# Kernel tuning notes

Measured on AMD Instinct MI355X. Metric: run time of the kernel, lower is better.

Reference implementation:

```python
"""Hybrid chunk-causal streaming-encoder trunk: DEPTH post-norm (DeepNorm) layers.

Each layer has two adaLN-modulated sub-layers.
  1. Token mixing: the modulated stream h feeds ONE combined input projection whose
     columns are split among three parallel head groups and the branch gates:
       A  differential attention (4 heads, two softmax maps per head, learned lambda,
          block-causal chunk mask, no positional encoding)
       B  forgetting attention (4 heads, FoX cumulative log-forget-gate logit bias,
          per-frame causal, no other positional encoding)
       C  multi-scale retention (4 heads, per-head decay, rotary angles,
          chunkwise-recurrent form, swish output gate)
     Each branch is projected to D_MODEL, merged with per-channel sigmoid gates
     (one per branch), then one output projection.
  2. Channel mixing: gated MLP with causal depthwise conv (width 3) before GELU.
  After each sub-layer: x <- LayerNorm(alpha * x + gate_c * sublayer(modulate(x, c))).
Inputs: x (BATCH, SEQ, D_MODEL) float32, c (BATCH, D_MODEL) float32, plus weights.
Output: (BATCH, SEQ, D_MODEL).
"""
import math
import jax, jax.numpy as jnp
from jax import lax
import numpy as np

D_MODEL = 1024
BATCH = 2
SEQ = 8192
DEPTH = 4

CHUNK = 64
QBLK = 128
A_HEADS = 4
A_DQK = 64
A_DV = 2 * A_DQK
B_HEADS = 4
B_DH = 128
C_HEADS = 4
C_DK = 128
C_DV = 256
ROPE_BASE = 10000.0
N_BRANCH = 3
D_FF = 2816
CONV_W = 3
LN_EPS = 1e-5
ALPHA = (2 * DEPTH) ** 0.25
BETA = (8 * DEPTH) ** -0.25

SPLITS = (A_HEADS * 2 * A_DQK, A_HEADS * 2 * A_DQK, A_HEADS * A_DV,
          B_HEADS * B_DH, B_HEADS * B_DH, B_HEADS * B_DH, B_HEADS,
          C_HEADS * C_DK, C_HEADS * C_DK, C_HEADS * C_DV, C_HEADS * C_DV,
          N_BRANCH * D_MODEL)
D_IN = int(sum(SPLITS))
SPLIT_IDX = tuple(int(v) for v in np.cumsum(SPLITS)[:-1])


def _layernorm(x, g, b):
    xf = x.astype(jnp.float32)
    mu = jnp.mean(xf, -1, keepdims=True)
    var = jnp.mean(jnp.square(xf - mu), -1, keepdims=True)
    return ((xf - mu) * lax.rsqrt(var + LN_EPS) * g + b).astype(x.dtype)


def _head_rmsnorm(o, g):
    of = o.astype(jnp.float32)
    of = of * lax.rsqrt(jnp.mean(jnp.square(of), -1, keepdims=True) + LN_EPS)
    return of * g.reshape(o.shape[2], o.shape[3])


def _head_groupnorm(o, g):
    of = o.astype(jnp.float32)
    mu = jnp.mean(of, -1, keepdims=True)
    var = jnp.mean(jnp.square(of - mu), -1, keepdims=True)
    return (of - mu) * lax.rsqrt(var + LN_EPS) * g.reshape(o.shape[2], o.shape[3])


def _query_blocks(t):
    t = t.reshape((t.shape[0], t.shape[1] // QBLK, QBLK) + t.shape[2:])
    return jnp.moveaxis(t, 1, 0)


def _merge_blocks(o):
    o = jnp.moveaxis(o, 0, 1)
    return o.reshape((o.shape[0], o.shape[1] * o.shape[2]) + o.shape[3:])


def _diff_attention(q, k, v, lam):
    S_ = q.shape[1]
    scale = A_DQK ** -0.5
    k_chunk = jnp.arange(S_) // CHUNK

    def block(args):
        qb, i = args
        s = jnp.einsum('bqhmd,bkhmd->bhmqk', qb, k).astype(jnp.float32) * scale
        q_chunk = (i * QBLK + jnp.arange(QBLK)) // CHUNK
        mask = k_chunk[None, :] <= q_chunk[:, None]
        p = jax.nn.softmax(jnp.where(mask, s, -jnp.inf), axis=-1)
        a = p[:, :, 0] - lam * p[:, :, 1]
        return jnp.einsum('bhqk,bkhe->bqhe', a.astype(v.dtype), v)

    o = lax.map(block, (_query_blocks(q), jnp.arange(S_ // QBLK)))
    return _merge_blocks(o)


def _forgetting_attention(q, k, v, log_f):
    S_ = q.shape[1]
    scale = B_DH ** -0.5
    F = jnp.cumsum(log_f, axis=1)
    Fk = jnp.transpose(F, (0, 2, 1))[:, :, None, :]
    pos = jnp.arange(S_)

    def block(args):
        qb, Fq, i = args
        s = jnp.einsum('bqhd,bkhd->bhqk', qb, k).astype(jnp.float32) * scale
        s = s + jnp.transpose(Fq, (0, 2, 1))[..., None] - Fk
        q_pos = i * QBLK + jnp.arange(QBLK)
        mask = pos[None, :] <= q_pos[:, None]
        p = jax.nn.softmax(jnp.where(mask, s, -jnp.inf), axis=-1)
        return jnp.einsum('bhqk,bkhd->bqhd', p.astype(v.dtype), v)

    o = lax.map(block, (_query_blocks(q), _query_blocks(F), jnp.arange(S_ // QBLK)))
    return _merge_blocks(o)


def _rotary(t, pos):
    half = t.shape[-1] // 2
    inv = 1.0 / (ROPE_BASE ** jnp.linspace(0.0, 1.0, half, dtype=jnp.float32))
    ang = pos.astype(jnp.float32)[:, None] * inv[None, :]
    cos, sin = jnp.cos(ang)[None, :, None, :], jnp.sin(ang)[None, :, None, :]
    tf = t.astype(jnp.float32)
    t1, t2 = tf[..., :half], tf[..., half:]
    return jnp.concatenate([t1 * cos - t2 * sin, t1 * sin + t2 * cos], axis=-1)


def _retention(q, k, v):
    B_, S_ = q.shape[0], q.shape[1]
    nc = S_ // CHUNK
    log_gamma = jnp.log(1.0 - 2.0 ** (-5.0 - jnp.arange(C_HEADS, dtype=jnp.float32)))
    pos = jnp.arange(S_)
    qc = _rotary(q, pos).reshape(B_, nc, CHUNK, C_HEADS, C_DK)
    kc = (_rotary(k, pos) * C_DK ** -0.5).reshape(B_, nc, CHUNK, C_HEADS, C_DK)
    vc = v.astype(jnp.float32).reshape(B_, nc, CHUNK, C_HEADS, C_DV)
    i = jnp.arange(CHUNK, dtype=jnp.float32)
    diff = i[:, None] - i[None, :]
    dmask = jnp.where(diff >= 0, jnp.exp(log_gamma[:, None, None] * jnp.maximum(diff, 0.0)), 0.0)
    s = jnp.einsum('bnihd,bnjhd->bnhij', qc, kc) * dmask
    inner = jnp.einsum('bnhij,bnjhe->bnihe', s, vc)
    q_dec = qc * jnp.exp(log_gamma[None, :] * (i[:, None] + 1.0))[:, :, None]
    k_dec = kc * jnp.exp(log_gamma[None, :] * (CHUNK - 1.0 - i[:, None]))[:, :, None]
    chunk_decay = jnp.exp(log_gamma * CHUNK)[None, :, None, None]

    def step(R, xs):
        qd, kd, vv = xs
        cross = jnp.einsum('bihd,bhde->bihe', qd, R)
        R = chunk_decay * R + jnp.einsum('bjhd,bjhe->bhde', kd, vv)
        return R, cross

    R0 = jnp.zeros((B_, C_HEADS, C_DK, C_DV), jnp.float32)
    _, cross = lax.scan(step, R0, (jnp.moveaxis(q_dec, 1, 0), jnp.moveaxis(k_dec, 1, 0),
                                   jnp.moveaxis(vc, 1, 0)))
    o = inner + jnp.moveaxis(cross, 0, 1)
    return o.reshape(B_, S_, C_HEADS, C_DV)


def _token_mixer(h, w_in, b_in, lam, lam_init, g_diff, g_ret, w_pa, w_pb, w_pc, w_out):
    B_, S_, _ = h.shape
    z = h @ w_in + b_in
    aq, ak, av, bq, bk, bv, bf, cq, ck, cv, cg, gates = jnp.split(z, SPLIT_IDX, axis=-1)
    ya = _diff_attention(aq.reshape(B_, S_, A_HEADS, 2, A_DQK), ak.reshape(B_, S_, A_HEADS, 2, A_DQK),
                         av.reshape(B_, S_, A_HEADS, A_DV), lam)
    ya = (_head_rmsnorm(ya, g_diff) * (1.0 - lam_init)).astype(h.dtype).reshape(B_, S_, -1)
    yb = _forgetting_attention(bq.reshape(B_, S_, B_HEADS, B_DH), bk.reshape(B_, S_, B_HEADS, B_DH),
                               bv.reshape(B_, S_, B_HEADS, B_DH),
                               jax.nn.log_sigmoid(bf.astype(jnp.float32)))
    yb = yb.reshape(B_, S_, -1)
    yc = _retention(cq.reshape(B_, S_, C_HEADS, C_DK), ck.reshape(B_, S_, C_HEADS, C_DK),
                    cv.reshape(B_, S_, C_HEADS, C_DV))
    yc = _head_groupnorm(yc, g_ret).astype(h.dtype).reshape(B_, S_, -1) * jax.nn.silu(cg)
    ga, gb, gc = jnp.split(jax.nn.sigmoid(gates), N_BRANCH, axis=-1)
    m = ga * (ya @ w_pa) + gb * (yb @ w_pb) + gc * (yc @ w_pc)
    return m @ w_out


def _conv_ffn(h, w_up, w_conv, b_conv, w_down):
    S_ = h.shape[1]
    u, g = jnp.split(h @ w_up, 2, axis=-1)
    up = jnp.pad(u, ((0, 0), (CONV_W - 1, 0), (0, 0)))
    conv = b_conv + up[:, 0:S_] * w_conv[0]
    for j in range(1, CONV_W):
        conv = conv + up[:, j:j + S_] * w_conv[j]
    return (jax.nn.gelu(conv, approximate=False) * g) @ w_down


def setup_inputs(seed: int = 0) -> dict:
    key = jax.random.key(seed)
    ks = jax.random.split(key, 24)
    nrm = lambda k, shape, s: jax.random.normal(k, shape, jnp.float32) * s
    D = D_MODEL
    return {
        "x": nrm(ks[0], (BATCH, SEQ, D), 1.0),
        "c": nrm(ks[1], (BATCH, D), 1.0),
        "w_ada": nrm(ks[2], (DEPTH, D, 6 * D), D ** -0.5),
        "b_ada": nrm(ks[3], (DEPTH, 6 * D), 0.02),
        "w_in": nrm(ks[4], (DEPTH, D, D_IN), D ** -0.5),
        "b_in": nrm(ks[5], (DEPTH, D_IN), 0.02),
        "lam_q1": nrm(ks[6], (DEPTH, A_DQK), 0.1),
        "lam_k1": nrm(ks[7], (DEPTH, A_DQK), 0.1),
        "lam_q2": nrm(ks[8], (DEPTH, A_DQK), 0.1),
        "lam_k2": nrm(ks[9], (DEPTH, A_DQK), 0.1),
        "g_diff": 1.0 + nrm(ks[10], (DEPTH, A_HEADS * A_DV), 0.02),
        "g_ret": 1.0 + nrm(ks[11], (DEPTH, C_HEADS * C_DV), 0.02),
        "w_pa": nrm(ks[12], (DEPTH, A_HEADS * A_DV, D), (A_HEADS * A_DV) ** -0.5),
        "w_pb": nrm(ks[13], (DEPTH, B_HEADS * B_DH, D), (B_HEADS * B_DH) ** -0.5),
        "w_pc": nrm(ks[14], (DEPTH, C_HEADS * C_DV, D), (C_HEADS * C_DV) ** -0.5),
        "w_out": nrm(ks[15], (DEPTH, D, D), BETA * D ** -0.5),
        "ln_g": 1.0 + nrm(ks[16], (DEPTH, 2, D), 0.02),
        "ln_b": nrm(ks[17], (DEPTH, 2, D), 0.02),
        "w_up": nrm(ks[18], (DEPTH, D, 2 * D_FF), D ** -0.5),
        "w_conv": nrm(ks[19], (DEPTH, CONV_W, D_FF), CONV_W ** -0.5),
        "b_conv": nrm(ks[20], (DEPTH, D_FF), 0.02),
        "w_down": nrm(ks[21], (DEPTH, D_FF, D), BETA * D_FF ** -0.5),
    }


def reference(x, c, w_ada, b_ada, w_in, b_in, lam_q1, lam_k1, lam_q2, lam_k2, g_diff, g_ret,
              w_pa, w_pb, w_pc, w_out, ln_g, ln_b, w_up, w_conv, b_conv, w_down):
    c_act = jax.nn.silu(c)
    for l in range(DEPTH):
        mod = c_act @ w_ada[l] + b_ada[l]
        sh1, sc1, gt1, sh2, sc2, gt2 = [m[:, None, :] for m in jnp.split(mod, 6, axis=-1)]
        lam_init = 0.8 - 0.6 * math.exp(-0.3 * l)
        lam = (jnp.exp(jnp.sum(lam_q1[l].astype(jnp.float32) * lam_k1[l].astype(jnp.float32)))
               - jnp.exp(jnp.sum(lam_q2[l].astype(jnp.float32) * lam_k2[l].astype(jnp.float32)))
               + lam_init)
        h = x * (1.0 + sc1) + sh1
        y = _token_mixer(h, w_in[l], b_in[l], lam, lam_init, g_diff[l], g_ret[l],
                         w_pa[l], w_pb[l], w_pc[l], w_out[l])
        x = _layernorm(ALPHA * x + gt1 * y, ln_g[l, 0], ln_b[l, 0])
        h = x * (1.0 + sc2) + sh2
        y = _conv_ffn(h, w_up[l], w_conv[l], b_conv[l], w_down[l])
        x = _layernorm(ALPHA * x + gt2 * y, ln_g[l, 1], ln_b[l, 1])
    return x
```

## Files before the change

kernel.hip:

```cpp
#include <hip/hip_runtime.h>
#include <hip/hip_cooperative_groups.h>
#include <cstdio>
#include <cstdint>
namespace cg = cooperative_groups;

typedef unsigned short bf16_t;
typedef short bf16x8 __attribute__((ext_vector_type(8)));
typedef float f32x4 __attribute__((ext_vector_type(4)));

constexpr int Dm = 1024, NB = 2, S = 8192, T = NB * S, DEPTH = 4, DFF = 2816, DIN = 9220, NIN = 9216;
constexpr float LN_EPS = 1e-5f;
constexpr float LOG2E = 1.4426950408889634f;
#define ALPHA_F 1.681792830507429f

#define DI __device__ __forceinline__
DI int otid() { int t = threadIdx.x; asm volatile("" : "+v"(t)); return t; }
DI int obid() { int b = blockIdx.x; asm volatile("" : "+s"(b)); return b; }

typedef __bf16 hbf2 __attribute__((ext_vector_type(2)));
typedef float f32x2 __attribute__((ext_vector_type(2)));
DI bf16_t f2bf(float x) { return __builtin_bit_cast(unsigned short, (__bf16)x); }
DI float bf2f(bf16_t v) { return __uint_as_float(((unsigned)v) << 16); }
DI float bflo(unsigned w) { return __uint_as_float(w << 16); }
DI float bfhi(unsigned w) { return __uint_as_float(w & 0xffff0000u); }
DI unsigned pack2(float a, float b) { f32x2 v = {a, b}; return __builtin_bit_cast(unsigned, __builtin_convertvector(v, hbf2)); }

struct Params {
    const float *x, *c, *w_ada, *b_ada, *w_in, *b_in, *lq1, *lk1, *lq2, *lk2, *g_diff, *g_ret, *w_pa, *w_pb, *w_pc, *w_out, *ln_g, *ln_b, *w_up, *w_conv, *b_conv, *w_down;
    float* out;
    unsigned* ctr; unsigned* bar; unsigned* kn;
    float *mod, *lamv, *wf, *binp, *cstab, *xbuf, *vbuf, *logf, *F, *oc;
    bf16_t *WinT, *WpaT, *WpbT, *WpcT, *WoutT, *WupT, *WdownT;
    bf16_t *h, *qa, *ka, *vta, *qb, *kb, *vtb, *cq, *ck, *cv, *cg, *gates, *oa, *yb, *ya, *yc, *ug, *act, *ckT, *kv;
};

#define LDS_BARRIER() do { asm volatile("s_waitcnt lgkmcnt(0)" ::: "memory"); __builtin_amdgcn_s_barrier(); asm volatile("" ::: "memory"); } while (0)
constexpr int BM = 128, BN = 128, BK = 64, LDP = BK + 8;
constexpr int SMEM_BYTES = 2 * (BM + BN) * LDP * 2;

DI int win_map(int n) {
    if (n < 3072) return n;
    if (n < 4096) { int r = n - 3072; int seg = r >> 9; r &= 511; int head = r >> 7; int c = r & 127; return 3076 + seg * 512 + head * 128 + (c >> 1) + 64 * (c & 1); }
    return n + 4;
}

DI void convert_tile(const float* __restrict__ src, int ldsrc, bf16_t* __restrict__ dst, int K, int tiles_n, int tile, int kind, float* lds) {
    const int tn = tile % tiles_n, tk = tile / tiles_n;
    const int tx = otid() & 63, ty = otid() >> 6;
    const int n = tn * 64 + tx;
    const int sn = kind == 1 ? win_map(n) : n;
    __syncthreads();
#pragma unroll 4
    for (int r = 0; r < 16; ++r) {
        const int kk = ty * 16 + r;
        lds[kk * 65 + tx] = src[(size_t)(tk * 64 + kk) * ldsrc + sn];
    }
    __syncthreads();
#pragma unroll 4
    for (int r = 0; r < 16; ++r) {
        const int nn = ty * 16 + r;
        dst[(size_t)(tn * 64 + nn) * K + tk * 64 + tx] = f2bf(lds[tx * 65 + nn]);
    }
}

DI void convert_layer(const Params& p, int l, float* lds) {
    const int n_in = 16 * 144, n_pa = 8 * 16, n_pb = 8 * 16, n_pc = 16 * 16, n_out = 16 * 16, n_up = 16 * 88, n_dn = 44 * 16;
    const int total = n_in + n_pa + n_pb + n_pc + n_out + n_up + n_dn;
    for (int it = obid(); it < total; it += gridDim.x) {
        int t = it;
        if (t < n_in) { convert_tile(p.w_in + (size_t)l * Dm * DIN, DIN, p.WinT, 1024, 144, t, 1, lds); continue; } t -= n_in;
        if (t < n_pa) { convert_tile(p.w_pa + (size_t)l * 512 * Dm, Dm, p.WpaT, 512, 16, t, 0, lds); continue; } t -= n_pa;
        if (t < n_pb) { convert_tile(p.w_pb + (size_t)l * 512 * Dm, Dm, p.WpbT, 512, 16, t, 0, lds); continue; } t -= n_pb;
        if (t < n_pc) { convert_tile(p.w_pc + (size_t)l * 1024 * Dm, Dm, p.WpcT, 1024, 16, t, 0, lds); continue; } t -= n_pc;
        if (t < n_out) { convert_tile(p.w_out + (size_t)l * Dm * Dm, Dm, p.WoutT, 1024, 16, t, 0, lds); continue; } t -= n_out;
        if (t < n_up) { convert_tile(p.w_up + (size_t)l * Dm * 2 * DFF, 2 * DFF, p.WupT, 1024, 88, t, 0, lds); continue; } t -= n_up;
        convert_tile(p.w_down + (size_t)l * DFF * Dm, Dm, p.WdownT, DFF, 16, t, 0, lds);
    }
    const int gtid = obid() * blockDim.x + otid(), gsz = gridDim.x * blockDim.x;
    for (int i = gtid; i < NIN; i += gsz) p.binp[i] = p.b_in[(size_t)l * DIN + win_map(i)];
    for (int i = gtid; i < 4096; i += gsz) { const int k = i >> 2, hh = i & 3; p.wf[i] = p.w_in[(size_t)l * Dm * DIN + (size_t)k * DIN + 3072 + hh]; }
    for (int i = gtid; i < 4; i += gsz) p.wf[4096 + i] = p.b_in[(size_t)l * DIN + 3072 + i];
}

DI float ex2(float x) { return __builtin_amdgcn_exp2f(x); }
DI float lg2gamma(int hd) { return hd == 0 ? -0.04580368961312479f : hd == 1 ? -0.02272007650008353f : hd == 2 ? -0.011315313227834146f : -0.005646563141142063f; }
DI float silu_f(float v) { return v / (1.f + __expf(-v)); }
DI float sigmoid_f(float v) { return 1.f / (1.f + __expf(-v)); }

DI void phase0_misc(const Params& p, float* lds) {
    for (int it = obid(); it < DEPTH * 96; it += gridDim.x) {
        const int l = it / 96, jb = it % 96;
        const int tx = otid() & 63, ks = otid() >> 6;
        const int j = jb * 64 + tx;
        const float* w = p.w_ada + (size_t)l * Dm * 6144 + j;
        float a0 = 0.f, a1 = 0.f;
#pragma unroll 8
        for (int k = ks * 256; k < ks * 256 + 256; ++k) {
            const float wv = w[(size_t)k * 6144];
            a0 += silu_f(p.c[k]) * wv; a1 += silu_f(p.c[Dm + k]) * wv;
        }
        __syncthreads();
        lds[(ks * 64 + tx) * 2] = a0; lds[(ks * 64 + tx) * 2 + 1] = a1;
        __syncthreads();
        if (ks == 0) {
            float s0 = 0.f, s1 = 0.f;
            for (int q = 0; q < 4; ++q) { s0 += lds[(q * 64 + tx) * 2]; s1 += lds[(q * 64 + tx) * 2 + 1]; }
            const float bb = p.b_ada[(size_t)l * 6144 + j];
            p.mod[((size_t)l * 2 + 0) * 6144 + j] = s0 + bb;
            p.mod[((size_t)l * 2 + 1) * 6144 + j] = s1 + bb;
        }
    }
    const int gtid = obid() * blockDim.x + otid(), gsz = gridDim.x * blockDim.x;
    if (gtid < 64) p.ctr[gtid] = 0u;
    if (obid() == 0 && otid() < 64 * DEPTH) {
        const int l = otid() >> 6, ln = otid() & 63;
        float a = p.lq1[l * 64 + ln] * p.lk1[l * 64 + ln], b = p.lq2[l * 64 + ln] * p.lk2[l * 64 + ln];
        for (int o = 32; o; o >>= 1) { a += __shfl_xor(a, o); b += __shfl_xor(b, o); }
        if (ln == 0) { const float li = 0.8f - 0.6f * expf(-0.3f * (float)l); p.lamv[2 * l] = expf(a) - expf(b) + li; p.lamv[2 * l + 1] = li; }
    }
}

DI void row_phase(const Params& p, const float* __restrict__ src, bool do_ln, const float* __restrict__ lng, const float* __restrict__ lnb,
                  float* __restrict__ xdst, const float* __restrict__ modl  , int sh_off, int sc_off, bool want_h, bool want_logf) {
    const int lane = otid() & 63, wv = otid() >> 6;
    if (want_logf && obid() == 0 && otid() < 32) p.kn[otid()] = 0u;
    for (int row = obid() * 4 + wv; row < T; row += gridDim.x * 4) {
        const int b = row / S;
        const float* sp = src + (size_t)row * Dm;
        f32x4 v[4];
#pragma unroll
        for (int i = 0; i < 4; ++i) v[i] = *(const f32x4*)(sp + i * 256 + lane * 4);
        if (do_ln) {
            float s = 0.f;
#pragma unroll
            for (int i = 0; i < 4; ++i) s += (v[i][0] + v[i][1]) + (v[i][2] + v[i][3]);
            for (int o = 32; o; o >>= 1) s += __shfl_xor(s, o);
            const float mu = s * (1.f / 1024.f);
            float q = 0.f;
#pragma unroll
            for (int i = 0; i < 4; ++i) { f32x4 d = v[i] - mu; q += (d[0] * d[0] + d[1] * d[1]) + (d[2] * d[2] + d[3] * d[3]); }
            for (int o = 32; o; o >>= 1) q += __shfl_xor(q, o);
            const float rstd = rsqrtf(q * (1.f / 1024.f) + LN_EPS);
#pragma unroll
            for (int i = 0; i < 4; ++i) {
                const f32x4 g = *(const f32x4*)(lng + i * 256 + lane * 4), bb = *(const f32x4*)(lnb + i * 256 + lane * 4);
                v[i] = (v[i] - mu) * rstd * g + bb;
            }
        }
        if (xdst) {
#pragma unroll
            for (int i = 0; i < 4; ++i) *(f32x4*)(xdst + (size_t)row * Dm + i * 256 + lane * 4) = v[i];
        }
        if (want_h) {
            const float* mb = modl + (size_t)b * 6144;
            float d0 = 0.f, d1 = 0.f, d2 = 0.f, d3 = 0.f;
#pragma unroll
            for (int i = 0; i < 4; ++i) {
                const int c0 = i * 256 + lane * 4;
                const f32x4 sc = *(const f32x4*)(mb + sc_off + c0), sh = *(const f32x4*)(mb + sh_off + c0);
                const f32x4 hv = v[i] * (1.f + sc) + sh;
                uint2 w; w.x = pack2(hv[0], hv[1]); w.y = pack2(hv[2], hv[3]);
                *(uint2*)(p.h + (size_t)row * Dm + c0) = w;
                if (want_logf) {
#pragma unroll
                    for (int j = 0; j < 4; ++j) {
                        const f32x4 wf = *(const f32x4*)(p.wf + (c0 + j) * 4);
                        d0 += hv[j] * wf[0]; d1 += hv[j] * wf[1]; d2 += hv[j] * wf[2]; d3 += hv[j] * wf[3];
                    }
                }
            }
            if (want_logf) {
                for (int o = 32; o; o >>= 1) { d0 += __shfl_xor(d0, o); d1 += __shfl_xor(d1, o); d2 += __shfl_xor(d2, o); d3 += __shfl_xor(d3, o); }
                if (lane < 4) {
                    float z = (lane == 0 ? d0 : lane == 1 ? d1 : lane == 2 ? d2 : d3) + p.wf[4096 + lane];
                    const float ls = fminf(z, 0.f) - log1pf(__expf(-fabsf(z)));
                    p.logf[(size_t)row * 4 + lane] = ls * LOG2E;
                }
            }
        }
    }
}

DI void scan_item(const Params& p, int item, float* lds) {
    const int b = item >> 2, hh = item & 3, tid = otid();
    const float* lp = p.logf + (size_t)b * S * 4 + hh;
    float loc[32]; float s = 0.f;
#pragma unroll
    for (int i = 0; i < 32; ++i) { s += lp[(size_t)(tid * 32 + i) * 4]; loc[i] = s; }
    __syncthreads();
    lds[tid] = s;
    __syncthreads();
    float pre = 0.f;
    for (int i = 0; i < tid; ++i) pre += lds[i];
    float* fp = p.F + (size_t)(b * 4 + hh) * S + tid * 32;
#pragma unroll
    for (int i = 0; i < 32; ++i) fp[i] = pre + loc[i];
    __syncthreads();
}

DI void gemm_kloop(const bf16_t* __restrict__ Ag, int lda, const bf16_t* __restrict__ Bg, int ldb, int K, f32x4 (&acc)[4][4], bf16_t* sm) {
    const int tid = otid(), lane = tid & 63, wid = tid >> 6, wr = wid >> 1, wc = wid & 1;
    bf16_t* sa = sm; bf16_t* sb = sm + 2 * BM * LDP;
    const int lrow = tid >> 3, lcc = tid & 7;
    const bf16_t* ap = Ag + (size_t)lrow * lda + lcc * 8;
    const bf16_t* bp = Bg + (size_t)lrow * ldb + lcc * 8;
    const size_t sA = (size_t)32 * lda, sB = (size_t)32 * ldb;
    uint4 ra0, ra1, ra2, ra3, rb0, rb1, rb2, rb3;
#define G_LOAD(koff) do { ra0 = *(const uint4*)(ap + (koff)); ra1 = *(const uint4*)(ap + sA + (koff)); ra2 = *(const uint4*)(ap + 2 * sA + (koff)); ra3 = *(const uint4*)(ap + 3 * sA + (koff)); \
                          rb0 = *(const uint4*)(bp + (koff)); rb1 = *(const uint4*)(bp + sB + (koff)); rb2 = *(const uint4*)(bp + 2 * sB + (koff)); rb3 = *(const uint4*)(bp + 3 * sB + (koff)); } while (0)
#define G_STORE(buf) do { bf16_t* da_ = sa + (buf) * BM * LDP + lrow * LDP + lcc * 8; bf16_t* db_ = sb + (buf) * BN * LDP + lrow * LDP + lcc * 8; \
        *(uint4*)(da_) = ra0; *(uint4*)(da_ + 32 * LDP) = ra1; *(uint4*)(da_ + 64 * LDP) = ra2; *(uint4*)(da_ + 96 * LDP) = ra3; \
        *(uint4*)(db_) = rb0; *(uint4*)(db_ + 32 * LDP) = rb1; *(uint4*)(db_ + 64 * LDP) = rb2; *(uint4*)(db_ + 96 * LDP) = rb3; } while (0)
    G_LOAD(0);
    G_STORE(0);
    LDS_BARRIER();
    const int nk = K / BK;
    const int fr = lane & 15, fq = lane >> 4;
    for (int kt = 0; kt < nk; ++kt) {
        const int cur = kt & 1;
        const bool more = kt + 1 < nk;
        if (more) G_LOAD((kt + 1) * BK);
        const bf16_t* ca = sa + cur * BM * LDP + (wr * 64 + fr) * LDP + fq * 8;
        const bf16_t* cb = sb + cur * BN * LDP + (wc * 64 + fr) * LDP + fq * 8;
#pragma unroll
        for (int kk = 0; kk < 2; ++kk) {
            bf16x8 af[4], bfr[4];
#pragma unroll
            for (int m = 0; m < 4; ++m) af[m] = *(const bf16x8*)(ca + m * 16 * LDP + kk * 32);
#pragma unroll
            for (int n = 0; n < 4; ++n) bfr[n] = *(const bf16x8*)(cb + n * 16 * LDP + kk * 32);
#pragma unroll
            for (int m = 0; m < 4; ++m)
#pragma unroll
                for (int n = 0; n < 4; ++n) acc[m][n] = __builtin_amdgcn_mfma_f32_16x16x32_bf16(bfr[n], af[m], acc[m][n], 0, 0, 0);
        }
        if (more) G_STORE(cur ^ 1);
        LDS_BARRIER();
    }
#undef G_LOAD
#undef G_STORE
}

DI void gemm_kloop2(const bf16_t* __restrict__ Ag, int lda, const bf16_t* __restrict__ Bg, int ldb, int K, f32x4 (&acc)[4][4], bf16_t* sm) {
    const int tid = otid(), lane = tid & 63, wid = tid >> 6, wr = wid >> 1, wc = wid & 1;
    bf16_t* sa = sm; bf16_t* sb = sm + 2 * BM * LDP;
    const int lrow = tid >> 3, lcc = tid & 7;
    const bf16_t* ap = Ag + (size_t)lrow * lda + lcc * 8;
    const bf16_t* bp = Bg + (size_t)lrow * ldb + lcc * 8;
    const size_t sA = (size_t)32 * lda, sB = (size_t)32 * ldb;
    uint4 xa0, xa1, xa2, xa3, xb0, xb1, xb2, xb3;
    uint4 ya0, ya1, ya2, ya3, yb0, yb1, yb2, yb3;
#define G2_LOAD(P, koff) do { P##a0 = *(const uint4*)(ap + (koff)); P##a1 = *(const uint4*)(ap + sA + (koff)); P##a2 = *(const uint4*)(ap + 2 * sA + (koff)); P##a3 = *(const uint4*)(ap + 3 * sA + (koff)); \
                              P##b0 = *(const uint4*)(bp + (koff)); P##b1 = *(const uint4*)(bp + sB + (koff)); P##b2 = *(const uint4*)(bp + 2 * sB + (koff)); P##b3 = *(const uint4*)(bp + 3 * sB + (koff)); } while (0)
#define G2_STORE(P, buf) do { bf16_t* da_ = sa + (buf) * BM * LDP + lrow * LDP + lcc * 8; bf16_t* db_ = sb + (buf) * BN * LDP + lrow * LDP + lcc * 8; \
        *(uint4*)(da_) = P##a0; *(uint4*)(da_ + 32 * LDP) = P##a1; *(uint4*)(da_ + 64 * LDP) = P##a2; *(uint4*)(da_ + 96 * LDP) = P##a3; \
        *(uint4*)(db_) = P##b0; *(uint4*)(db_ + 32 * LDP) = P##b1; *(uint4*)(db_ + 64 * LDP) = P##b2; *(uint4*)(db_ + 96 * LDP) = P##b3; } while (0)
#define G2_COMPUTE(buf) do { \
        const bf16_t* ca = sa + (buf) * BM * LDP + (wr * 64 + fr) * LDP + fq * 8; \
        const bf16_t* cb = sb + (buf) * BN * LDP + (wc * 64 + fr) * LDP + fq * 8; \
        _Pragma("unroll") for (int kk = 0; kk < 2; ++kk) { \
            bf16x8 af[4], bfr[4]; \
            _Pragma("unroll") for (int m = 0; m < 4; ++m) af[m] = *(const bf16x8*)(ca + m * 16 * LDP + kk * 32); \
            _Pragma("unroll") for (int n = 0; n < 4; ++n) bfr[n] = *(const bf16x8*)(cb + n * 16 * LDP + kk * 32); \
            _Pragma("unroll") for (int m = 0; m < 4; ++m) _Pragma("unroll") for (int n = 0; n < 4; ++n) acc[m][n] = __builtin_amdgcn_mfma_f32_16x16x32_bf16(bfr[n], af[m], acc[m][n], 0, 0, 0); \
        } } while (0)
    const int nk = K / BK;
    const int fr = lane & 15, fq = lane >> 4;
    G2_LOAD(x, 0);
    G2_LOAD(y, BK);
    G2_STORE(x, 0);
    LDS_BARRIER();
    for (int kt = 0; kt < nk; kt += 2) {
        const int kx = kt + 2 < nk ? kt + 2 : nk - 2, ky = kt + 3 < nk ? kt + 3 : nk - 1;
        G2_LOAD(x, kx * BK);
        __builtin_amdgcn_sched_barrier(0);
        G2_COMPUTE(0);
        G2_STORE(y, 1);
        LDS_BARRIER();
        G2_LOAD(y, ky * BK);
        __builtin_amdgcn_sched_barrier(0);
        G2_COMPUTE(1);
        G2_STORE(x, 0);
        LDS_BARRIER();
    }
#undef G2_LOAD
#undef G2_STORE
#undef G2_COMPUTE
}

DI void tile_coords(int tile, int nM, int nN, int& mt, int& nt) {
    const int G = gridDim.x;
    if ((G & 7) == 0 && (nM & 63) == 0 && (nM * nN) % G == 0) {
        const int b = tile % G, k = tile / G, per = G >> 3;
        const int xcd = b & 7, slot = b >> 3;
        const int li = k * per + slot;
        const int mh = li / (8 * nN), rem = li % (8 * nN);
        nt = rem >> 3; mt = (mh * 8 + (rem & 7)) * 8 + xcd;
        return;
    }
    const int band = tile / (16 * nN), r = tile % (16 * nN);
    mt = band * 16 + (r & 15); nt = r >> 4;
}

DI void zero_acc(f32x4 (&acc)[4][4]) {
#pragma unroll
    for (int m = 0; m < 4; ++m)
#pragma unroll
        for (int n = 0; n < 4; ++n) acc[m][n] = (f32x4){0.f, 0.f, 0.f, 0.f};
}


constexpr int BM2 = 256, BK2 = 32, LDP2 = BK2 + 8;
DI void gemm_kloop3(const bf16_t* __restrict__ Ag, int lda, const bf16_t* __restrict__ Bg, int ldb, int K, f32x4 (&acc)[8][4], bf16_t* sm) {
    const int tid = otid(), lane = tid & 63, wid = tid >> 6, wr = wid >> 1, wc = wid & 1;
    bf16_t* sa = sm; bf16_t* sb = sm + 2 * BM2 * LDP2;
    const int lrow = tid >> 2, lcc = tid & 3;
    const bf16_t* ap = Ag + (size_t)lrow * lda + lcc * 8;
    const int prow = ((lrow >> 2) & 3) * 16 + (lrow >> 4) * 4 + (lrow & 3);
    const bf16_t* bp = Bg + (size_t)prow * ldb + lcc * 8;
    const size_t sA = (size_t)64 * lda, sB = (size_t)64 * ldb;
    const int fr = lane & 15, fq = lane >> 4;
    uint4 a0, a1, a2, a3, b0, b1;
#define G3_LOAD(koff) do { a0 = *(const uint4*)(ap + (koff)); a1 = *(const uint4*)(ap + sA + (koff)); a2 = *(const uint4*)(ap + 2 * sA + (koff)); a3 = *(const uint4*)(ap + 3 * sA + (koff)); \
                           b0 = *(const uint4*)(bp + (koff)); b1 = *(const uint4*)(bp + sB + (koff)); } while (0)
#define G3_STORE(buf) do { bf16_t* da_ = sa + (buf) * BM2 * LDP2 + lrow * LDP2 + lcc * 8; bf16_t* db_ = sb + (buf) * BN * LDP2 + lrow * LDP2 + lcc * 8; \
        *(uint4*)(da_) = a0; *(uint4*)(da_ + 64 * LDP2) = a1; *(uint4*)(da_ + 128 * LDP2) = a2; *(uint4*)(da_ + 192 * LDP2) = a3; \
        *(uint4*)(db_) = b0; *(uint4*)(db_ + 64 * LDP2) = b1; } while (0)
    G3_LOAD(0);
    G3_STORE(0);
    LDS_BARRIER();
    const int nk = K / BK2;
    for (int kt = 0; kt < nk; ++kt) {
        const int cur = kt & 1;
        const bool more = kt + 1 < nk;
        if (more) G3_LOAD((kt + 1) * BK2);
        const bf16_t* ca = sa + cur * BM2 * LDP2 + (wr * 128 + fr) * LDP2 + fq * 8;
        const bf16_t* cb = sb + cur * BN * LDP2 + (wc * 64 + fr) * LDP2 + fq * 8;
        bf16x8 af[8], bfr[4];
#pragma unroll
        for (int m = 0; m < 8; ++m) af[m] = *(const bf16x8*)(ca + m * 16 * LDP2);
#pragma unroll
        for (int n = 0; n < 4; ++n) bfr[n] = *(const bf16x8*)(cb + n * 16 * LDP2);
        __builtin_amdgcn_s_setprio(1);
#pragma unroll
        for (int m = 0; m < 8; ++m)
#pragma unroll
            for (int n = 0; n < 4; ++n) acc[m][n] = __builtin_amdgcn_mfma_f32_16x16x32_bf16(bfr[n], af[m], acc[m][n], 0, 0, 0);
        __builtin_amdgcn_s_setprio(0);
        if (more) G3_STORE(cur ^ 1);
        LDS_BARRIER();
    }
#undef G3_LOAD
#undef G3_STORE
}
DI void zero_acc8(f32x4 (&acc)[8][4]) {
#pragma unroll
    for (int m = 0; m < 8; ++m)
#pragma unroll
        for (int n = 0; n < 4; ++n) acc[m][n] = (f32x4){0.f, 0.f, 0.f, 0.f};
}
DI void st4_wt(bf16_t* dst, f32x4 v) { const unsigned long long w = (unsigned long long)pack2(v[0], v[1]) | ((unsigned long long)pack2(v[2], v[3]) << 32); __hip_atomic_store((unsigned long long*)dst, w, __ATOMIC_RELAXED, __HIP_MEMORY_SCOPE_AGENT); }
DI void st4(bf16_t* dst, f32x4 v) { uint2 w; w.x = pack2(v[0], v[1]); w.y = pack2(v[2], v[3]); *(uint2*)dst = w; }

DI void st8(bf16_t* dst, f32x4 a, f32x4 b) { uint4 w; w.x = pack2(a[0], a[1]); w.y = pack2(a[2], a[3]); w.z = pack2(b[0], b[1]); w.w = pack2(b[2], b[3]); *(uint4*)dst = w; }
DI f32x4 rot4(f32x4 v, int s, int i0) {
    const float a0 = (float)s * ex2(-(float)i0 * 0.21091607f), a1 = (float)s * ex2(-(float)(i0 + 1) * 0.21091607f);
    float r0 = a0 * 0.15915494309189535f, r1 = a1 * 0.15915494309189535f;
    r0 -= floorf(r0); r1 -= floorf(r1);
    float c0_ = __builtin_amdgcn_cosf(r0), s0_ = __builtin_amdgcn_sinf(r0), c1_ = __builtin_amdgcn_cosf(r1), s1_ = __builtin_amdgcn_sinf(r1);
    asm volatile("s_nop 15\n\ts_nop 15" : "+v"(c0_), "+v"(s0_), "+v"(c1_), "+v"(s1_));
    f32x4 o; o[0] = v[0] * c0_ - v[1] * s0_; o[1] = v[0] * s0_ + v[1] * c0_; o[2] = v[2] * c1_ - v[3] * s1_; o[3] = v[2] * s1_ + v[3] * c1_;
    return o;
}
DI void epi_inproj(const Params& p, int row, int col, f32x4 v0, f32x4 v1) {
    v0 += *(const f32x4*)(p.binp + col); v1 += *(const f32x4*)(p.binp + col + 4);
    const int b = row / S, s = row % S;
    if (col < 512) { st8(p.qa + (size_t)row * 512 + col, v0 * (0.125f * LOG2E), v1 * (0.125f * LOG2E)); }
    else if (col < 1024) { st8(p.ka + (size_t)row * 512 + (col - 512), v0, v1); }
    else if (col < 1536) { const int c = col - 1024, hh = c >> 7, e = c & 127; bf16_t* d = p.vta + ((size_t)(b * 4 + hh) * 128 + e) * S + s;
#pragma unroll
        for (int j = 0; j < 4; ++j) { d[(size_t)j * S] = f2bf(v0[j]); d[(size_t)(j + 4) * S] = f2bf(v1[j]); } }
    else if (col < 2048) { st8(p.qb + (size_t)row * 512 + (col - 1536), v0 * (0.08838834764831845f * LOG2E), v1 * (0.08838834764831845f * LOG2E)); }
    else if (col < 2560) {
        st8(p.kb + (size_t)row * 512 + (col - 2048), v0, v1);
        float ss = 0.f;
#pragma unroll
        for (int j = 0; j < 4; ++j) { const float x0 = bf2f(f2bf(v0[j])), x1 = bf2f(f2bf(v1[j])); ss += x0 * x0 + x1 * x1; }
        ss += __shfl_xor(ss, 16); ss += __shfl_xor(ss, 32);
#pragma unroll
        for (int o = 8; o; o >>= 1) ss = fmaxf(ss, __shfl_xor(ss, o));
        const int c = col - 2048, grp = ((c >> 6) & 1) * 2 + ((c >> 3) & 1);
        if ((otid() & 63) == 0) atomicMax(p.kn + (b * 4 + (c >> 7)) * 4 + grp, __float_as_uint(ss));
    }
    else if (col < 3072) { const int c = col - 2560, hh = c >> 7, e = c & 127; bf16_t* d = p.vtb + ((size_t)(b * 4 + hh) * 128 + e) * S + s;
#pragma unroll
        for (int j = 0; j < 4; ++j) { d[(size_t)j * S] = f2bf(v0[j]); d[(size_t)(j + 4) * S] = f2bf(v1[j]); } }
    else if (col < 4096) {
        const int r = col - 3072, seg = r >> 9, c = r & 511, cc = c & 127, i0 = cc >> 1, hd = c >> 7;
        f32x4 o0 = rot4(v0, s, i0), o1 = rot4(v1, s, i0 + 2);
        const float lg = lg2gamma(hd);
        const int ic = s & 63;
        float e1_ = ex2(lg * (float)(ic + 1)), e2_ = ex2(-lg * (float)(ic + 1)), e3_ = ex2(lg * (float)(63 - ic));
        asm volatile("s_nop 15\n\ts_nop 15" : "+v"(e1_), "+v"(e2_), "+v"(e3_));
        if (seg == 0) st8(p.cq + (size_t)row * 512 + c, o0 * e1_, o1 * e1_);
        else {
            o0 = o0 * 0.08838834764831845f; o1 = o1 * 0.08838834764831845f;
            st8(p.ck + (size_t)row * 512 + c, o0 * e2_, o1 * e2_);
            const f32x4 d0 = o0 * e3_, d1 = o1 * e3_;
            bf16_t* d = p.ckT + ((size_t)(b * 4 + hd) * 128 + cc) * S + s;
#pragma unroll
            for (int j = 0; j < 4; ++j) { d[(size_t)j * S] = f2bf(d0[j]); d[(size_t)(j + 4) * S] = f2bf(d1[j]); }
        }
    }
    else if (col < 5120) { const int c = col - 4096; bf16_t* d = p.cv + ((size_t)b * 1024 + c) * S + s;
#pragma unroll
        for (int j = 0; j < 4; ++j) { d[(size_t)j * S] = f2bf(v0[j]); d[(size_t)(j + 4) * S] = f2bf(v1[j]); } }
    else if (col < 6144) { f32x4 o0, o1; for (int j = 0; j < 4; ++j) { o0[j] = silu_f(v0[j]); o1[j] = silu_f(v1[j]); } st8(p.cg + (size_t)row * 1024 + (col - 5120), o0, o1); }
    else { f32x4 o0, o1; for (int j = 0; j < 4; ++j) { o0[j] = sigmoid_f(v0[j]); o1[j] = sigmoid_f(v1[j]); } st8(p.gates + (size_t)row * 3072 + (col - 6144), o0, o1); }
}

DI void phase_inproj(const Params& p, bf16_t* sm) {
    const int nM = T / BM2, nN = NIN / BN;
    const int lane = otid() & 63, wid = otid() >> 6, wr = wid >> 1, wc = wid & 1;
    for (int tile = obid(); tile < nM * nN; tile += gridDim.x) {
        int mt, nt; tile_coords(tile, nM, nN, mt, nt);
        f32x4 acc[8][4]; zero_acc8(acc);
        gemm_kloop3(p.h + (size_t)mt * BM2 * Dm, Dm, p.WinT + (size_t)nt * BN * Dm, Dm, Dm, acc, sm);
#pragma unroll
        for (int m = 0; m < 8; ++m)
#pragma unroll
            for (int n2 = 0; n2 < 2; ++n2) epi_inproj(p, mt * BM2 + wr * 128 + m * 16 + (lane & 15), nt * BN + wc * 64 + (lane >> 4) * 16 + n2 * 8, acc[m][2 * n2], acc[m][2 * n2 + 1]);
    }
}

DI void phase_branch(const Params& p, bf16_t* sm) {
    const int nM = T / BM, nN = Dm / BN;
    const int lane = otid() & 63, wid = otid() >> 6, wr = wid >> 1, wc = wid & 1;
    for (int tile = obid(); tile < nM * nN; tile += gridDim.x) {
        int mt, nt; tile_coords(tile, nM, nN, mt, nt);
        f32x4 tot[4][4]; zero_acc(tot);
#pragma unroll 1
        for (int br = 0; br < 3; ++br) {
            const bf16_t* A = br == 0 ? p.ya : br == 1 ? p.yb : p.yc;
            const bf16_t* W = br == 0 ? p.WpaT : br == 1 ? p.WpbT : p.WpcT;
            const int K = br == 2 ? 1024 : 512;
            f32x4 acc[4][4]; zero_acc(acc);
            gemm_kloop(A + (size_t)mt * BM * K, K, W + (size_t)nt * BN * K, K, K, acc, sm);
#pragma unroll
            for (int m = 0; m < 4; ++m)
#pragma unroll
                for (int n = 0; n < 4; ++n) {
                    const int row = mt * BM + wr * 64 + m * 16 + (lane & 15), col = nt * BN + wc * 64 + n * 16 + (lane >> 4) * 4;
                    const uint2 g = *(const uint2*)(p.gates + (size_t)row * 3072 + br * 1024 + col);
                    tot[m][n][0] += bflo(g.x) * acc[m][n][0]; tot[m][n][1] += bfhi(g.x) * acc[m][n][1];
                    tot[m][n][2] += bflo(g.y) * acc[m][n][2]; tot[m][n][3] += bfhi(g.y) * acc[m][n][3];
                }
        }
#pragma unroll
        for (int m = 0; m < 4; ++m)
#pragma unroll
            for (int n = 0; n < 4; ++n) {
                const int row = mt * BM + wr * 64 + m * 16 + (lane & 15), col = nt * BN + wc * 64 + n * 16 + (lane >> 4) * 4;
                st4(p.h + (size_t)row * Dm + col, tot[m][n]);
            }
    }
}

DI void phase_gemm_res(const Params& p, const bf16_t* A, int K, const bf16_t* Wt, const float* xres, const float* modl, int gt_off, bf16_t* sm) {
    const int nM = T / BM2, nN = Dm / BN;
    const int lane = otid() & 63, wid = otid() >> 6, wr = wid >> 1, wc = wid & 1;
    for (int tile = obid(); tile < nM * nN; tile += gridDim.x) {
        int mt, nt; tile_coords(tile, nM, nN, mt, nt);
        f32x4 acc[8][4]; zero_acc8(acc);
        gemm_kloop3(A + (size_t)mt * BM2 * K, K, Wt + (size_t)nt * BN * K, K, K, acc, sm);
#pragma unroll
        for (int m = 0; m < 8; ++m)
#pragma unroll
            for (int n = 0; n < 4; ++n) {
                const int row = mt * BM2 + wr * 128 + m * 16 + (lane & 15), col = nt * BN + wc * 64 + (lane >> 4) * 16 + n * 4;
                const int b = row / S;
                const f32x4 xr = *(const f32x4*)(xres + (size_t)row * Dm + col);
                const f32x4 gt = *(const f32x4*)(modl + (size_t)b * 6144 + gt_off + col);
                *(f32x4*)(p.vbuf + (size_t)row * Dm + col) = xr * ALPHA_F + gt * acc[m][n];
            }
    }
}

DI void phase_up(const Params& p, bf16_t* sm) {
    const int nM = T / BM2, nN = 2 * DFF / BN;
    const int lane = otid() & 63, wid = otid() >> 6, wr = wid >> 1, wc = wid & 1;
    for (int tile = obid(); tile < nM * nN; tile += gridDim.x) {
        int mt, nt; tile_coords(tile, nM, nN, mt, nt);
        f32x4 acc[8][4]; zero_acc8(acc);
        gemm_kloop3(p.h + (size_t)mt * BM2 * Dm, Dm, p.WupT + (size_t)nt * BN * Dm, Dm, Dm, acc, sm);
#pragma unroll
        for (int m = 0; m < 8; ++m)
#pragma unroll
            for (int n2 = 0; n2 < 2; ++n2) {
                const int row = mt * BM2 + wr * 128 + m * 16 + (lane & 15), col = nt * BN + wc * 64 + (lane >> 4) * 16 + n2 * 8;
                st8(p.ug + (size_t)row * (2 * DFF) + col, acc[m][2 * n2], acc[m][2 * n2 + 1]);
            }
    }
}

DI void phase_conv(const Params& p, int l) {
    const int gtid = obid() * blockDim.x + otid(), gsz = gridDim.x * blockDim.x;
    const float* wc = p.w_conv + (size_t)l * 3 * DFF; const float* bc = p.b_conv + (size_t)l * DFF;
    for (int i = gtid; i < T * (DFF / 8); i += gsz) {
        const int row = i / (DFF / 8), c8 = (i % (DFF / 8)) * 8, s = row % S;
        const bf16_t* up = p.ug + (size_t)row * (2 * DFF) + c8;
        const uint4 u0 = *(const uint4*)up;
        uint4 u1 = make_uint4(0, 0, 0, 0), u2 = make_uint4(0, 0, 0, 0);
        if (s >= 1) u1 = *(const uint4*)(up - 2 * DFF);
        if (s >= 2) u2 = *(const uint4*)(up - 4 * DFF);
        const uint4 gg = *(const uint4*)(up + DFF);
        const unsigned a0[4] = {u0.x, u0.y, u0.z, u0.w}, a1[4] = {u1.x, u1.y, u1.z, u1.w}, a2[4] = {u2.x, u2.y, u2.z, u2.w}, ag[4] = {gg.x, gg.y, gg.z, gg.w};
        float cv[8], t[8], e[8];
#pragma unroll
        for (int h4 = 0; h4 < 2; ++h4) {
            const f32x4 w0 = *(const f32x4*)(wc + c8 + 4 * h4), w1 = *(const f32x4*)(wc + DFF + c8 + 4 * h4), w2 = *(const f32x4*)(wc + 2 * DFF + c8 + 4 * h4), bb = *(const f32x4*)(bc + c8 + 4 * h4);
#pragma unroll
            for (int k = 0; k < 4; ++k) {
                const int j = 2 * h4 + (k >> 1); const bool hi = k & 1;
                const float x0 = hi ? bfhi(a0[j]) : bflo(a0[j]), x1 = hi ? bfhi(a1[j]) : bflo(a1[j]), x2 = hi ? bfhi(a2[j]) : bflo(a2[j]);
                cv[4 * h4 + k] = bb[k] + w0[k] * x2 + w1[k] * x1 + w2[k] * x0;
            }
        }
#pragma unroll
        for (int k = 0; k < 8; ++k) { t[k] = __builtin_amdgcn_rcpf(fabsf(cv[k]) * 0.2316418882f + 1.0f); e[k] = ex2(cv[k] * cv[k] * (-0.72134752044f)); }
        asm volatile("s_nop 15\n\ts_nop 15" : "+v"(t[0]), "+v"(t[1]), "+v"(t[2]), "+v"(t[3]), "+v"(t[4]), "+v"(t[5]), "+v"(t[6]), "+v"(t[7]));
        asm volatile("s_nop 3" : "+v"(e[0]), "+v"(e[1]), "+v"(e[2]), "+v"(e[3]), "+v"(e[4]), "+v"(e[5]), "+v"(e[6]), "+v"(e[7]));
        unsigned o[4];
#pragma unroll
        for (int j = 0; j < 4; ++j) {
            float rr[2];
#pragma unroll
            for (int hl = 0; hl < 2; ++hl) {
                const int k = 2 * j + hl;
                float q = t[k] * 0.5307027145f + (-0.7265760135f); q = q * t[k] + 0.7107068705f; q = q * t[k] + (-0.142248368f); q = q * t[k] + 0.127414796f; q = q * t[k];
                const float m = cv[k] * (q * e[k]);
                const float gl = cv[k] < 0.f ? m : cv[k] - m;
                rr[hl] = gl * (hl ? bfhi(ag[j]) : bflo(ag[j]));
            }
            o[j] = pack2(rr[0], rr[1]);
        }
        *(uint4*)(p.act + (size_t)row * DFF + c8) = make_uint4(o[0], o[1], o[2], o[3]);
    }
}

template <int MODE>
DI void naive_attn(const Params& p, int item) {
    constexpr int D = MODE == 0 ? 64 : 128;
    constexpr int DV = MODE == 2 ? 256 : 128;
    constexpr int SW = DV / 4;
    constexpr int NH = MODE == 0 ? 8 : 4;
    const int tid = otid(), lane = tid & 63;
    const int sl = __builtin_amdgcn_readfirstlane(tid >> 6);
    const int qblk = 127 - (item % 128), hh = (item / 128) % NH, b = item / (128 * NH);
    const int q = qblk * 64 + lane; const size_t tq = (size_t)b * S + q;
    const bf16_t *Q, *Kp;
    if (MODE == 0) { Q = p.qa + tq * 512 + hh * 64; Kp = p.ka + (size_t)b * S * 512 + hh * 64; }
    else if (MODE == 1) { Q = p.qb + tq * 512 + hh * 128; Kp = p.kb + (size_t)b * S * 512 + hh * 128; }
    else { Q = p.cq + tq * 512 + hh * 128; Kp = p.ck + (size_t)b * S * 512 + hh * 128; }
    unsigned qp[D / 2];
#pragma unroll
    for (int i = 0; i < D / 8; ++i) { const uint4 t = ((const uint4*)Q)[i]; qp[4 * i] = t.x; qp[4 * i + 1] = t.y; qp[4 * i + 2] = t.z; qp[4 * i + 3] = t.w; }
    float acc[SW];
#pragma unroll
    for (int i = 0; i < SW; ++i) acc[i] = 0.f;
    float mx = -INFINITY, lsum = 0.f;
    const int send = (qblk + 1) * 64;
    float Fq = 0.f; const float* Fk = nullptr;
    if (MODE == 1) { Fk = p.F + (size_t)(b * 4 + hh) * S; Fq = Fk[q]; }
    float lg = 0.f;
    if (MODE == 2) lg = log2f(1.0f - exp2f(-5.0f - (float)hh));
    for (int s = 0; s < send; ++s) {
        const uint4* kr = (const uint4*)(Kp + (size_t)s * 512);
        float sc = 0.f;
#pragma unroll
        for (int i = 0; i < D / 8; ++i) {
            const uint4 kv = kr[i];
            sc += bflo(qp[4 * i]) * bflo(kv.x) + bfhi(qp[4 * i]) * bfhi(kv.x);
            sc += bflo(qp[4 * i + 1]) * bflo(kv.y) + bfhi(qp[4 * i + 1]) * bfhi(kv.y);
            sc += bflo(qp[4 * i + 2]) * bflo(kv.z) + bfhi(qp[4 * i + 2]) * bfhi(kv.z);
            sc += bflo(qp[4 * i + 3]) * bflo(kv.w) + bfhi(qp[4 * i + 3]) * bfhi(kv.w);
            if ((i & 3) == 3) asm volatile("" ::: "memory");
        }
        float w, corr = 1.f;
        if (MODE == 2) {
            w = (s <= q) ? sc * exp2f((float)(q - s) * lg) : 0.f;
        } else {
            if (MODE == 1) sc += Fq - Fk[s];
            const bool valid = (MODE == 0) || (s <= q);
            if (valid) {
                const float mn = fmaxf(mx, sc);
                corr = exp2f(mx - mn); w = exp2f(sc - mn); mx = mn;
                lsum = lsum * corr + w;
            } else { w = 0.f; }
        }
        if (MODE == 2) {
            const uint4* vr = (const uint4*)(p.cv + ((size_t)b * S + s) * 1024 + hh * 256 + sl * SW);
#pragma unroll
            for (int i = 0; i < SW / 8; ++i) {
                const uint4 vv = vr[i];
                acc[8 * i] += w * bflo(vv.x); acc[8 * i + 1] += w * bfhi(vv.x); acc[8 * i + 2] += w * bflo(vv.y); acc[8 * i + 3] += w * bfhi(vv.y);
                acc[8 * i + 4] += w * bflo(vv.z); acc[8 * i + 5] += w * bfhi(vv.z); acc[8 * i + 6] += w * bflo(vv.w); acc[8 * i + 7] += w * bfhi(vv.w);
            }
        } else {
            const bf16_t* vt = (MODE == 0 ? p.vta + ((size_t)(b * 4 + (hh >> 1)) * 128 + sl * SW) * S : p.vtb + ((size_t)(b * 4 + hh) * 128 + sl * SW) * S) + s;
#pragma unroll
            for (int i = 0; i < SW; ++i) { acc[i] = acc[i] * corr + w * bf2f(*vt); vt += S; asm volatile("" : "+v"(vt)); }
        }
    }
    if (MODE == 2) {
        float* o = p.oc + tq * 1024 + hh * 256 + sl * SW;
#pragma unroll
        for (int i = 0; i < SW / 4; ++i) *(f32x4*)(o + 4 * i) = (f32x4){acc[4 * i], acc[4 * i + 1], acc[4 * i + 2], acc[4 * i + 3]};
    } else {
        const float inv = 1.f / lsum;
        bf16_t* o = (MODE == 0 ? p.oa + tq * 1024 + hh * 128 : p.yb + tq * 512 + hh * 128) + sl * SW;
#pragma unroll
        for (int i = 0; i < SW / 8; ++i) {
            uint4 w4; w4.x = pack2(acc[8 * i] * inv, acc[8 * i + 1] * inv); w4.y = pack2(acc[8 * i + 2] * inv, acc[8 * i + 3] * inv);
            w4.z = pack2(acc[8 * i + 4] * inv, acc[8 * i + 5] * inv); w4.w = pack2(acc[8 * i + 6] * inv, acc[8 * i + 7] * inv);
            ((uint4*)o)[i] = w4;
        }
    }
}


typedef float f32x16 __attribute__((ext_vector_type(16)));
DI bf16x8 pack8(float a0, float a1, float a2, float a3, float a4, float a5, float a6, float a7) {
    typedef unsigned u32x4 __attribute__((ext_vector_type(4)));
    u32x4 w; w[0] = pack2(a0, a1); w[1] = pack2(a2, a3); w[2] = pack2(a4, a5); w[3] = pack2(a6, a7);
    return __builtin_bit_cast(bf16x8, w);
}

template <int MODE>
DI void flash_item(const Params& p, int b, int hh, int qi, unsigned char* smem) {
    constexpr int D = MODE == 0 ? 64 : 128, KST = D + 8, VST = 68, KS = D / 16;
    constexpr int KBYTES = 64 * KST * 2, VBYTES = 128 * VST * 2, BUFB = KBYTES + VBYTES + 256;
    constexpr int NKC = D / 32, CPR = D / 8;
    const int tid = otid(), lane = tid & 63, w = tid >> 6, r = lane & 31, hf = lane >> 5;
    const int q0 = qi * 128 + w * 32;
    const size_t tq = (size_t)b * S + q0 + r;
    bf16x8 qf[KS];
    {
        const bf16_t* qptr = (MODE == 0 ? p.qa + tq * 512 + hh * 64 : p.qb + tq * 512 + hh * 128) + hf * 8;
#pragma unroll
        for (int ks = 0; ks < KS; ++ks) qf[ks] = *(const bf16x8*)(qptr + ks * 16);
    }
    const float* fbase = p.F + (size_t)(b * 4 + (MODE == 1 ? hh : 0)) * S;
    float Fq = 0.f; if (MODE == 1) Fq = fbase[q0 + r];
    const bf16_t* kbase = MODE == 0 ? p.ka + (size_t)b * S * 512 + hh * 64 : p.kb + (size_t)b * S * 512 + hh * 128;
    const bf16_t* vbase = MODE == 0 ? p.vta + (size_t)(b * 4 + (hh >> 1)) * 128 * S : p.vtb + (size_t)(b * 4 + hh) * 128 * S;
    const int ntiles = 2 * qi + 2, wlast = 2 * qi + (w >> 1);
// ... 505 lines not shown
```

Baseline: 9.016 ms.

## Use direct global-to-LDS loads with triple buffering and XOR swizzle in GEMM

The GEMM k-loop now uses global_load_lds to copy A and B tiles straight into shared memory, skipping the register round trip and the explicit LDS store. It uses a three-stage ring buffer with prefetch depth two, replacing double buffering. Padding is replaced by an XOR chunk swizzle to avoid bank conflicts. This raises LDS footprint to 72KB per block, which could lower occupancy, and depends on correct vmcnt accounting and on the allocated smem size.

```diff
diff --git a/kernel.hip b/kernel.hip
--- a/kernel.hip
+++ b/kernel.hip
@@ -311,47 +311,49 @@
 
 
 constexpr int BM2 = 256, BK2 = 32, LDP2 = BK2 + 8;
+typedef __attribute__((address_space(3))) unsigned lds_u32;
 DI void gemm_kloop3(const bf16_t* __restrict__ Ag, int lda, const bf16_t* __restrict__ Bg, int ldb, int K, f32x4 (&acc)[8][4], bf16_t* sm) {
     const int tid = otid(), lane = tid & 63, wid = tid >> 6, wr = wid >> 1, wc = wid & 1;
-    bf16_t* sa = sm; bf16_t* sb = sm + 2 * BM2 * LDP2;
-    const int lrow = tid >> 2, lcc = tid & 3;
-    const bf16_t* ap = Ag + (size_t)lrow * lda + lcc * 8;
-    const int prow = ((lrow >> 2) & 3) * 16 + (lrow >> 4) * 4 + (lrow & 3);
-    const bf16_t* bp = Bg + (size_t)prow * ldb + lcc * 8;
-    const size_t sA = (size_t)64 * lda, sB = (size_t)64 * ldb;
+    unsigned char* base = (unsigned char*)sm;
     const int fr = lane & 15, fq = lane >> 4;
-    uint4 a0, a1, a2, a3, b0, b1;
-#define G3_LOAD(koff) do { a0 = *(const uint4*)(ap + (koff)); a1 = *(const uint4*)(ap + sA + (koff)); a2 = *(const uint4*)(ap + 2 * sA + (koff)); a3 = *(const uint4*)(ap + 3 * sA + (koff)); \
-                           b0 = *(const uint4*)(bp + (koff)); b1 = *(const uint4*)(bp + sB + (koff)); } while (0)
-#define G3_STORE(buf) do { bf16_t* da_ = sa + (buf) * BM2 * LDP2 + lrow * LDP2 + lcc * 8; bf16_t* db_ = sb + (buf) * BN * LDP2 + lrow * LDP2 + lcc * 8; \
-        *(uint4*)(da_) = a0; *(uint4*)(da_ + 64 * LDP2) = a1; *(uint4*)(da_ + 128 * LDP2) = a2; *(uint4*)(da_ + 192 * LDP2) = a3; \
-        *(uint4*)(db_) = b0; *(uint4*)(db_ + 64 * LDP2) = b1; } while (0)
-    G3_LOAD(0);
-    G3_STORE(0);
-    LDS_BARRIER();
+    const int lr = lane >> 2, chunk = (lane & 3) ^ ((lane >> 4) & 3);
+    const bf16_t* ga[4]; const bf16_t* gb[2];
+#pragma unroll
+    for (int i = 0; i < 4; ++i) ga[i] = Ag + (size_t)((wid * 4 + i) * 16 + lr) * lda + chunk * 8;
+#pragma unroll
+    for (int i = 0; i < 2; ++i) { const int rho = (wid * 2 + i) * 16 + lr; const int r64 = rho & 63; const int grow = (rho & 64) + ((r64 >> 2) & 3) * 16 + (r64 >> 4) * 4 + (r64 & 3); gb[i] = Bg + (size_t)grow * ldb + chunk * 8; }
+#define G4_ISSUE(buf, koff) do { \
+        _Pragma("unroll") for (int i_ = 0; i_ < 4; ++i_) __builtin_amdgcn_global_load_lds((const unsigned*)(ga[i_] + (koff)), (lds_u32*)(base + (buf) * 16384 + (wid * 4 + i_) * 1024), 16, 0, 0); \
+        _Pragma("unroll") for (int i_ = 0; i_ < 2; ++i_) __builtin_amdgcn_global_load_lds((const unsigned*)(gb[i_] + (koff)), (lds_u32*)(base + 49152 + (buf) * 8192 + (wid * 2 + i_) * 1024), 16, 0, 0); } while (0)
     const int nk = K / BK2;
+    const int slot16 = (fq ^ ((fr >> 2) & 3)) * 16;
+    G4_ISSUE(0, 0);
+    G4_ISSUE(1, BK2);
+    asm volatile("s_waitcnt vmcnt(6)" ::: "memory");
+    __builtin_amdgcn_s_barrier(); asm volatile("" ::: "memory");
+    int cur = 0;
     for (int kt = 0; kt < nk; ++kt) {
-        const int cur = kt & 1;
-        const bool more = kt + 1 < nk;
-        if (more) G3_LOAD((kt + 1) * BK2);
-        const bf16_t* ca = sa + cur * BM2 * LDP2 + (wr * 128 + fr) * LDP2 + fq * 8;
-        const bf16_t* cb = sb + cur * BN * LDP2 + (wc * 64 + fr) * LDP2 + fq * 8;
+        const bool more2 = kt + 2 < nk;
+        const int nb = cur == 0 ? 2 : cur - 1;
+        if (more2) G4_ISSUE(nb, (kt + 2) * BK2);
+        const unsigned char* ca = base + cur * 16384 + (wr * 128 + fr) * 64 + slot16;
+        const unsigned char* cb = base + 49152 + cur * 8192 + (wc * 64 + fr) * 64 + slot16;
         bf16x8 af[8], bfr[4];
 #pragma unroll
-        for (int m = 0; m < 8; ++m) af[m] = *(const bf16x8*)(ca + m * 16 * LDP2);
-#pragma unroll
-        for (int n = 0; n < 4; ++n) bfr[n] = *(const bf16x8*)(cb + n * 16 * LDP2);
+        for (int m = 0; m < 8; ++m) af[m] = *(const bf16x8*)(ca + m * 16 * 64);
+#pragma unroll
+        for (int n = 0; n < 4; ++n) bfr[n] = *(const bf16x8*)(cb + n * 16 * 64);
         __builtin_amdgcn_s_setprio(1);
 #pragma unroll
         for (int m = 0; m < 8; ++m)
 #pragma unroll
             for (int n = 0; n < 4; ++n) acc[m][n] = __builtin_amdgcn_mfma_f32_16x16x32_bf16(bfr[n], af[m], acc[m][n], 0, 0, 0);
         __builtin_amdgcn_s_setprio(0);
-        if (more) G3_STORE(cur ^ 1);
-        LDS_BARRIER();
-    }
-#undef G3_LOAD
-#undef G3_STORE
+        if (more2) asm volatile("s_waitcnt vmcnt(6) lgkmcnt(0)" ::: "memory"); else asm volatile("s_waitcnt vmcnt(0) lgkmcnt(0)" ::: "memory");
+        __builtin_amdgcn_s_barrier(); asm volatile("" ::: "memory");
+        cur = cur == 2 ? 0 : cur + 1;
+    }
+#undef G4_ISSUE
 }
 DI void zero_acc8(f32x4 (&acc)[8][4]) {
 #pragma unroll
```

New measurement: 8.840 ms. No clear change (-2.0%).
